# Kernel tuning notes

Hardware: AMD Instinct MI355X
Metric: run time of the kernel (lower is better)

The kernel has to match this reference:

```python
import math
import jax, jax.numpy as jnp
from jax import lax
import numpy as np

D_MODEL = 1024
BATCH = 8
SEQ = 4096
DEPTH = 4

GRID_W = 64
CTX_LEN = 256
EPS = 1e-6

MLA_HEADS = 4
MLA_Q_LORA = 256
MLA_KV_LORA = 128
MLA_NOPE = 128
MLA_ROPE = 64
MLA_V = 128
MLA_WIDTH = MLA_HEADS * MLA_V
MLA_SCALE = (MLA_NOPE + MLA_ROPE) ** -0.5
ROPE_BASE = 10000.0
Q_BLOCK = 128

CM_GROUPS = 4
CM_WIDTH = 256
CM_GROUP_DIM = CM_WIDTH // CM_GROUPS
CM_CHUNK = 128

SSD_WIDTH = 256
SSD_HEAD_DIM = 64
SSD_HEADS = SSD_WIDTH // SSD_HEAD_DIM
SSD_GROUPS = 2
SSD_STATE = 128
SSD_CONV = 3
SSD_CHUNK = 128
SSD_CONV_DIM = SSD_WIDTH + 2 * SSD_GROUPS * SSD_STATE

MIX_WIDTH = MLA_WIDTH + CM_WIDTH + SSD_WIDTH
D_FF = 4 * D_MODEL

IN_PARTS = [MLA_Q_LORA, MLA_KV_LORA, MLA_ROPE, 2 * CM_WIDTH, SSD_WIDTH, SSD_CONV_DIM, 2 * SSD_HEADS]
IN_WIDTH = sum(IN_PARTS)
IN_SPLIT_IDX = [int(i) for i in np.cumsum(IN_PARTS)[:-1]]


def rmsnorm(x, g):
    xf = x.astype(jnp.float32)
    y = xf * lax.rsqrt(jnp.mean(xf * xf, axis=-1, keepdims=True) + EPS)
    return (y * g.astype(jnp.float32)).astype(x.dtype)


def layernorm(x, g):
    xf = x.astype(jnp.float32)
    mu = jnp.mean(xf, axis=-1, keepdims=True)
    var = jnp.mean(jnp.square(xf - mu), axis=-1, keepdims=True)
    return ((xf - mu) * lax.rsqrt(var + EPS) * g.astype(jnp.float32)).astype(x.dtype)


def modulate(h, shift, scale):
    return h * (1 + scale) + shift


def split_projection(p):
    return jnp.split(p, IN_SPLIT_IDX, axis=-1)


def axial_rope_angles(n_tokens):
    rows_n = n_tokens // GRID_W
    row = jnp.repeat(jnp.arange(rows_n, dtype=jnp.float32), GRID_W)
    col = jnp.tile(jnp.arange(GRID_W, dtype=jnp.float32), rows_n)
    axis_dim = MLA_ROPE // 2
    inv_freq = ROPE_BASE ** (-jnp.arange(0, axis_dim, 2, dtype=jnp.float32) / axis_dim)
    return row[:, None] * inv_freq, col[:, None] * inv_freq


def rotate_half(x, ang):
    x1, x2 = jnp.split(x, 2, axis=-1)
    cos = jnp.cos(ang)[None, :, None, :].astype(x.dtype)
    sin = jnp.sin(ang)[None, :, None, :].astype(x.dtype)
    return jnp.concatenate([x1 * cos - x2 * sin, x1 * sin + x2 * cos], axis=-1)


def apply_axial_rope(x, ang_row, ang_col):
    xr, xc = jnp.split(x, 2, axis=-1)
    return jnp.concatenate([rotate_half(xr, ang_row), rotate_half(xc, ang_col)], axis=-1)


def mla_q(x_q, g_q, w_uq):
    b, l, _ = x_q.shape
    q = (rmsnorm(x_q, g_q) @ w_uq).reshape(b, l, MLA_HEADS, MLA_NOPE + MLA_ROPE)
    return q[..., :MLA_NOPE], q[..., MLA_NOPE:]


def mla_kv(x_kv, x_kr, g_kv, w_ukv):
    b, l, _ = x_kv.shape
    kv = (rmsnorm(x_kv, g_kv) @ w_ukv).reshape(b, l, MLA_HEADS, MLA_NOPE + MLA_V)
    return kv[..., :MLA_NOPE], x_kr[:, :, None, :], kv[..., MLA_NOPE:]


def join_heads(nope, rope):
    rope = jnp.broadcast_to(rope, nope.shape[:-1] + (MLA_ROPE,))
    return jnp.concatenate([nope, rope], axis=-1)


def softmax_attend(q, k, v):
    s = jnp.einsum('bqhd,bkhd->bhqk', q, k).astype(jnp.float32) * MLA_SCALE
    p = jax.nn.softmax(s, axis=-1).astype(v.dtype)
    return jnp.einsum('bhqk,bkhd->bqhd', p, v)


def blocked_attention(q, k, v):
    b, l, h, d = q.shape
    nb = l // Q_BLOCK
    qb = q.reshape(b, nb, Q_BLOCK, h, d).transpose(1, 0, 2, 3, 4)
    o = lax.map(lambda blk: softmax_attend(blk, k, v), qb)
    return o.transpose(1, 0, 2, 3, 4).reshape(b, l, h * v.shape[-1])


def chunk_token_mlp(x_cm, g_norm, w_s, b_s):
    b, l, _ = x_cm.shape
    u, v = jnp.split(jax.nn.gelu(x_cm), 2, axis=-1)
    v = layernorm(v, g_norm).reshape(b, l // CM_CHUNK, CM_CHUNK, CM_GROUPS, CM_GROUP_DIM)
    v = jnp.einsum('gts,bcsgd->bctgd', w_s, v) + b_s.T[:, :, None]
    return u * v.reshape(b, l, CM_WIDTH)


def depthwise_conv(x, w, bias):
    ch = x.shape[-1]
    y = lax.conv_general_dilated(x, w[:, None, :], window_strides=(1,),
                                 padding=[(SSD_CONV // 2, SSD_CONV // 2)],
                                 dimension_numbers=('NWC', 'WIO', 'NWC'),
                                 feature_group_count=ch)
    return y + bias


def segsum(a):
    t = a.shape[-1]
    x = jnp.broadcast_to(a[..., None], a.shape + (t,))
    x = jnp.where(jnp.tril(jnp.ones((t, t), dtype=bool), -1), x, 0.0)
    xs = jnp.cumsum(x, axis=-2)
    return jnp.where(jnp.tril(jnp.ones((t, t), dtype=bool), 0), xs, -jnp.inf)


def ssd_chunked_scan(x, a, bm, cm, init_state, want_y):
    b, l, h, p = x.shape
    nc = l // SSD_CHUNK
    x = x.reshape(b, nc, SSD_CHUNK, h, p)
    bm = bm.reshape(b, nc, SSD_CHUNK, h, -1)
    cm = cm.reshape(b, nc, SSD_CHUNK, h, -1)
    a = a.reshape(b, nc, SSD_CHUNK, h).transpose(0, 3, 1, 2)
    a_cum = jnp.cumsum(a, axis=-1)
    decay_to_end = jnp.exp(a_cum[..., -1:] - a_cum).transpose(0, 2, 3, 1)[..., None]
    chunk_states = jnp.einsum('bclhn,bclhp->bchpn', bm * decay_to_end, x)
    states = jnp.concatenate([init_state[:, None], chunk_states], axis=1)
    chunk_decay = jnp.exp(segsum(jnp.pad(a_cum[..., -1], ((0, 0), (0, 0), (1, 0)))))
    states = jnp.einsum('bhzc,bchpn->bzhpn', chunk_decay, states)
    final_state = states[:, -1]
    if not want_y:
        return None, final_state
    scores = jnp.einsum('bclhn,bcshn->bhcls', cm, bm) * jnp.exp(segsum(a))
    y_diag = jnp.einsum('bhcls,bcshp->bclhp', scores, x)
    decay_from_start = jnp.exp(a_cum).transpose(0, 2, 3, 1)[..., None]
    y_off = jnp.einsum('bclhn,bchpn->bclhp', cm * decay_from_start, states[:, :-1])
    return (y_diag + y_off).reshape(b, l, h, p), final_state


def flip_seq(t, rev):
    return jnp.flip(t, axis=1) if rev else t


def ssd_mixer(z, xbc, dt_raw, conv_w, conv_b, dt_bias, a_log, d_skip, g_norm, init_states, want_y):
    b, l, _ = xbc.shape
    f32 = jnp.float32
    xbc = jax.nn.silu(depthwise_conv(xbc, conv_w, conv_b)).astype(f32)
    xs, bm, cm = jnp.split(xbc, [SSD_WIDTH, SSD_WIDTH + SSD_GROUPS * SSD_STATE], axis=-1)
    xs = xs.reshape(b, l, SSD_HEADS, SSD_HEAD_DIM)
    rep = SSD_HEADS // SSD_GROUPS
    bm = jnp.repeat(bm.reshape(b, l, SSD_GROUPS, SSD_STATE), rep, axis=2)
    cm = jnp.repeat(cm.reshape(b, l, SSD_GROUPS, SSD_STATE), rep, axis=2)
    dt = jax.nn.softplus(dt_raw.astype(f32).reshape(b, l, 2, SSD_HEADS) + dt_bias.astype(f32))
    a = -jnp.exp(a_log.astype(f32))
    d = d_skip.astype(f32)
    ys, finals = [], []
    for direction in range(2):
        rev = direction == 1
        dt_d = flip_seq(dt[:, :, direction], rev)
        x_d = flip_seq(xs, rev)
        y_d, fin = ssd_chunked_scan(x_d * dt_d[..., None], dt_d * a[direction],
                                    flip_seq(bm, rev), flip_seq(cm, rev),
                                    init_states[direction].astype(f32), want_y)
        finals.append(fin)
        if want_y:
            ys.append(flip_seq(y_d, rev) + d[direction][:, None] * xs)
    final_states = jnp.stack(finals)
    if not want_y:
        return None, final_states
    y = (ys[0] + ys[1]).reshape(b, l, SSD_WIDTH).astype(z.dtype)
    return rmsnorm(y * jax.nn.silu(z), g_norm), final_states


def sq_relu_mlp(h, w1, w2):
    return jnp.square(jax.nn.relu(h @ w1)) @ w2


def setup_inputs(seed: int = 0) -> dict:
    key = jax.random.key(seed)
    ks = jax.random.split(key, 32)
    f32 = jnp.float32

    def nrm(k, shape, scale):
        return jax.random.normal(k, shape, f32) * scale

    def gain(k, shape):
        return 1.0 + 0.05 * jax.random.normal(k, shape, f32)

    dt0 = jnp.exp(jax.random.uniform(ks[20], (DEPTH, 2, SSD_HEADS), f32, math.log(1e-3), math.log(1e-1)))
    return {
        'x': nrm(ks[0], (BATCH, SEQ, D_MODEL), 1.0),
        'c': nrm(ks[1], (BATCH, D_MODEL), 1.0),
        'ctx': nrm(ks[2], (BATCH, CTX_LEN, D_MODEL), 1.0),
        'c_ctx': nrm(ks[3], (D_MODEL,), 1.0),
        'w_ada': nrm(ks[4], (DEPTH, D_MODEL, 6 * D_MODEL), 0.5 * D_MODEL ** -0.5),
        'b_ada': nrm(ks[5], (DEPTH, 6 * D_MODEL), 0.02),
        'g_pre_mix': gain(ks[6], (DEPTH, D_MODEL)),
        'g_post_mix': gain(ks[7], (DEPTH, D_MODEL)),
        'g_pre_ff': gain(ks[8], (DEPTH, D_MODEL)),
        'g_post_ff': gain(ks[9], (DEPTH, D_MODEL)),
        'w_in': nrm(ks[10], (DEPTH, D_MODEL, IN_WIDTH), D_MODEL ** -0.5),
        'g_q': gain(ks[11], (DEPTH, MLA_Q_LORA)),
        'w_uq': nrm(ks[12], (DEPTH, MLA_Q_LORA, MLA_HEADS * (MLA_NOPE + MLA_ROPE)), MLA_Q_LORA ** -0.5),
        'g_kv': gain(ks[13], (DEPTH, MLA_KV_LORA)),
        'w_ukv': nrm(ks[14], (DEPTH, MLA_KV_LORA, MLA_HEADS * (MLA_NOPE + MLA_V)), MLA_KV_LORA ** -0.5),
        'cm_norm_g': gain(ks[15], (DEPTH, CM_WIDTH)),
        'cm_w_s': nrm(ks[16], (DEPTH, CM_GROUPS, CM_CHUNK, CM_CHUNK), CM_CHUNK ** -0.5),
        'cm_b_s': 1.0 + nrm(ks[17], (DEPTH, CM_GROUPS, CM_CHUNK), 0.02),
        'ssd_conv_w': nrm(ks[18], (DEPTH, SSD_CONV, SSD_CONV_DIM), SSD_CONV ** -0.5),
        'ssd_conv_b': nrm(ks[19], (DEPTH, SSD_CONV_DIM), 0.02),
        'ssd_dt_bias': dt0 + jnp.log(-jnp.expm1(-dt0)),
        'ssd_a_log': jnp.log(jax.random.uniform(ks[21], (DEPTH, 2, SSD_HEADS), f32, 1.0, 16.0)),
        'ssd_d': gain(ks[22], (DEPTH, 2, SSD_HEADS)),
        'ssd_norm_g': gain(ks[23], (DEPTH, SSD_WIDTH)),
        'w_out': nrm(ks[24], (DEPTH, MIX_WIDTH, D_MODEL), MIX_WIDTH ** -0.5),
        'w_ff1': nrm(ks[25], (DEPTH, D_MODEL, D_FF), D_MODEL ** -0.5),
        'w_ff2': nrm(ks[26], (DEPTH, D_FF, D_MODEL), D_FF ** -0.5),
    }


def reference(x, c, ctx, c_ctx, w_ada, b_ada, g_pre_mix, g_post_mix, g_pre_ff, g_post_ff,
              w_in, g_q, w_uq, g_kv, w_ukv, cm_norm_g, cm_w_s, cm_b_s,
              ssd_conv_w, ssd_conv_b, ssd_dt_bias, ssd_a_log, ssd_d, ssd_norm_g,
              w_out, w_ff1, w_ff2):
    b, n_lat, _ = x.shape
    n_ctx = ctx.shape[1]
    ang_row, ang_col = axial_rope_angles(n_lat)
# ... rest of the reference not shown
```

## Files before the change

kernel.hip:

```cpp
#include <hip/hip_runtime.h>
#include <hip/hip_cooperative_groups.h>
#include <cstdio>
namespace cg = cooperative_groups;

#define DI __device__ __forceinline__
typedef unsigned short u16;
using bf16x8 = __attribute__((ext_vector_type(8))) short;
using s16x4 = __attribute__((ext_vector_type(4))) short;
using f32x16 = __attribute__((ext_vector_type(16))) float;
using u32x4 = __attribute__((ext_vector_type(4))) unsigned;
using u32x2 = __attribute__((ext_vector_type(2))) unsigned;
using f32x4 = __attribute__((ext_vector_type(4))) float;
typedef __bf16 bf2_t __attribute__((ext_vector_type(2)));
typedef float f2_t __attribute__((ext_vector_type(2)));
#define MFMA(a, b, c) __builtin_amdgcn_mfma_f32_32x32x16_bf16((a), (b), (c), 0, 0, 0)

constexpr int NB = 8, SEQ = 4096, CTX = 256, SP = 4352, T = NB * SP, D = 1024, DFF = 4096;
constexpr int NIN = 1992, NINP = 2048, NCH = 34, DEPTH = 4;
constexpr int NTHR = 512;
constexpr int VT = 256;
constexpr int VSMEM = 75 * 1024;
constexpr int SMEM_BYTES = 2 * VSMEM;
constexpr float EPS = 1e-6f;

struct Params {
  const float *x, *c, *ctx, *c_ctx, *w_ada, *b_ada, *g_pre_mix, *g_post_mix, *g_pre_ff, *g_post_ff, *w_in, *g_q, *w_uq,
      *g_kv, *w_ukv, *cm_norm_g, *cm_w_s, *cm_b_s, *conv_w, *conv_b, *dt_bias, *a_log, *ssd_d, *ssd_norm_g, *w_out,
      *w_ff1, *w_ff2;
  float* out;
  u16 *wt_in, *wt_uq, *wt_ukv, *wt_out, *wt_ff1, *wt_ff2, *wsb;
  float *mod, *ropetab, *atot, *xctx;
  u16 *P, *Q, *Kn, *Kr, *Vt, *Hd;
  u16* Y;
  float* dtraw;
  u16* H;
  float* CS;
  u16* F;
  float* ytmp;
};

DI int ltid() { int t = threadIdx.x; asm volatile("" : "+v"(t)); return t; }
DI int lbid() { int t = blockIdx.x; asm volatile("" : "+s"(t)); return t; }
DI int crow(int e, int h) { return (e & 3) + 8 * (e >> 2) + 4 * h; }
DI unsigned pack2(float a, float b) {
  f2_t v = {a, b};
  bf2_t r = __builtin_convertvector(v, bf2_t);
  return __builtin_bit_cast(unsigned, r);
}
DI u16 f2bf(float a) { return (u16)(pack2(a, 0.f) & 0xffffu); }
DI float bf2f(u16 v) { return __uint_as_float(((unsigned)v) << 16); }
DI float bflo(unsigned w) { return __uint_as_float(w << 16); }
DI float bfhi(unsigned w) { return __uint_as_float(w & 0xffff0000u); }
DI bf16x8 pack8(float a0, float a1, float a2, float a3, float a4, float a5, float a6, float a7) {
  u32x4 u;
  u.x = pack2(a0, a1); u.y = pack2(a2, a3); u.z = pack2(a4, a5); u.w = pack2(a6, a7);
  return __builtin_bit_cast(bf16x8, u);
}
DI float wave_sum(float v) {
#pragma unroll
  for (int o = 32; o > 0; o >>= 1) v += __shfl_xor(v, o);
  return v;
}
DI float silu_f(float y) { return y * __builtin_amdgcn_rcpf(1.f + __expf(-y)); }
DI float gelu_f(float x) {
  float u = 0.7978845608028654f * (x + 0.044715f * x * x * x);
  float t = 1.f - 2.f * __builtin_amdgcn_rcpf(1.f + __expf(2.f * u));
  return 0.5f * x * (1.f + t);
}
DI float softplus_f(float x) { return x > 20.f ? x : log1pf(__expf(x)); }
DI float uw(const u32x4& v, int i) {
  unsigned w = (i >> 1) == 0 ? v.x : (i >> 1) == 1 ? v.y : (i >> 1) == 2 ? v.z : v.w;
  return (i & 1) ? bfhi(w) : bflo(w);
}

template <bool HAS_T, class ElemF, class StoreF, class StoreTF, class UseTF>
DI void gemm_tile(const u16* __restrict__ A, int lda, const u16* __restrict__ Bt, int ldb, int K, int m0, int n0,
                  char* smem, ElemF elem, StoreF store, StoreTF storeT, UseTF useT) {
  constexpr int LS = 72;
  constexpr int STAGE = 2 * 256 * LS;
  u16* base = (u16*)smem;
  const int tid = ltid(), lane = tid & 63, wid = tid >> 6, wm = wid >> 2, wn = wid & 3, r = lane & 31, h = lane >> 5;
  f32x16 acc[4][2];
#pragma unroll
  for (int i = 0; i < 4; ++i)
#pragma unroll
    for (int j = 0; j < 2; ++j)
#pragma unroll
      for (int e = 0; e < 16; ++e) acc[i][j][e] = 0.f;
  u32x4 ra[4], rb[4];
  const int lrow = tid >> 3, lcp = (tid & 7) * 8;
  const u16* ga = A + (size_t)(m0 + lrow) * lda + lcp;
  const u16* gb = Bt + (size_t)(n0 + lrow) * ldb + lcp;
  const int wofs = lrow * LS + lcp;
  const int aofs = (wm * 128 + r) * LS + h * 8;
  const int bofs = 256 * LS + (wn * 64 + r) * LS + h * 8;
#define GLOAD(kt_)                                                           \
  _Pragma("unroll") for (int i = 0; i < 4; ++i) {                            \
    ra[i] = *(const u32x4*)(ga + (size_t)(64 * i) * lda + (kt_) * 64);       \
    rb[i] = *(const u32x4*)(gb + (size_t)(64 * i) * ldb + (kt_) * 64);       \
  }
#define SWRITE(st_)                                                          \
  _Pragma("unroll") for (int i = 0; i < 4; ++i) {                            \
    *(u32x4*)((st_) + wofs + 64 * i * LS) = ra[i];                           \
    *(u32x4*)((st_) + 256 * LS + wofs + 64 * i * LS) = rb[i];                \
  }
#define FREAD(dst_, st_, kk_)                                                                      \
  _Pragma("unroll") for (int i = 0; i < 4; ++i) af[dst_][i] = *(const bf16x8*)((st_) + aofs + i * 32 * LS + (kk_) * 16); \
  _Pragma("unroll") for (int j = 0; j < 2; ++j) bfr[dst_][j] = *(const bf16x8*)((st_) + bofs + j * 32 * LS + (kk_) * 16);
#define MMAS(src_)                                                           \
  _Pragma("unroll") for (int i = 0; i < 4; ++i)                              \
  _Pragma("unroll") for (int j = 0; j < 2; ++j) acc[i][j] = MFMA(bfr[src_][j], af[src_][i], acc[i][j]);
  const int nk = K >> 6;
  bf16x8 af[2][4], bfr[2][2];
  GLOAD(0);
  __syncthreads();
  SWRITE(base);
  if (nk > 1) { GLOAD(1); }
  __syncthreads();
  FREAD(0, base, 0);
  for (int kt = 0; kt < nk; ++kt) {
    u16* cur = base + (kt & 1) * STAGE;
// ... 62 lines not shown
DI int xcd_tile(int it, int ntiles, int skip_tail = 0) {
  const int b = lbid(), g = gridDim.x;
  const int local = (b >> 3) + it * (g >> 3);
  const int per = ntiles >> 3;
  return local < per - skip_tail ? (b & 7) * per + local : -1;
}

DI void conv_tile(const float* __restrict__ src, int K, int N, u16* __restrict__ dst, const float* __restrict__ scale,
                  int tk, int tn, char* smem) {
  float* tile = (float*)smem;
  const int tid = ltid(), tx = tid & 63, ty = tid >> 6;
  const int k0 = tk * 64, n0 = tn * 64;
  __syncthreads();
#pragma unroll 4
  for (int i = 0; i < 8; ++i) {
    int kr = ty + 8 * i;
    float v = 0.f;
    if (n0 + tx < N) v = src[(size_t)(k0 + kr) * N + n0 + tx];
    if (scale) v *= scale[k0 + kr];
    tile[kr * 65 + tx] = v;
  }
  __syncthreads();
#pragma unroll 4
  for (int i = 0; i < 8; ++i) {
    int nr = ty + 8 * i;
    dst[(size_t)(n0 + nr) * K + k0 + tx] = f2bf(tile[tx * 65 + nr]);
  }
}

DI void convert_weights(const float* src, int K, int N, int Npad, u16* dst, const float* scale, char* smem) {
  const int tks = K / 64, tns = Npad / 64;
  for (int t = lbid(); t < tks * tns; t += gridDim.x) conv_tile(src, K, N, dst, scale, t / tns, t % tns, smem);
}

DI void prologue_phase(const Params& p, char* smem) {
  float* sc = (float*)smem;
  float* red = sc + 9 * 1024;
  const int tid = ltid();
  for (int i = tid; i < 9 * 1024; i += NTHR) {
    int j = i >> 10, k = i & 1023;
    float v = j < 8 ? p.c[j * 1024 + k] : p.c_ctx[k];
    sc[i] = v / (1.f + __expf(-v));
  }
  __syncthreads();
  for (int task = lbid(); task < DEPTH * 96; task += gridDim.x) {
    const int l = task / 96, n0 = (task % 96) * 64, nn = tid & 63, kq = tid >> 6;
    float acc[9];
#pragma unroll
    for (int j = 0; j < 9; ++j) acc[j] = 0.f;
    const float* w = p.w_ada + ((size_t)l * 1024 + kq * 128) * 6144 + n0 + nn;
    const float* scq = sc + kq * 128;
#pragma unroll 4
    for (int k = 0; k < 128; ++k) {
      float wv = w[(size_t)k * 6144];
#pragma unroll
      for (int j = 0; j < 9; ++j) acc[j] += scq[j * 1024 + k] * wv;
    }
#pragma unroll
    for (int j = 0; j < 9; ++j) red[(kq * 9 + j) * 64 + nn] = acc[j];
    __syncthreads();
    for (int idx = tid; idx < 576; idx += NTHR) {
      int j = idx >> 6, n2 = idx & 63;
      float s = p.b_ada[l * 6144 + n0 + n2];
#pragma unroll
      for (int q = 0; q < 8; ++q) s += red[(q * 9 + j) * 64 + n2];
      p.mod[(size_t)(l * 9 + j) * 6144 + n0 + n2] = s;
    }
    __syncthreads();
  }
  if (lbid() == gridDim.x - 1) {
    for (int i = tid; i < 64 * 16; i += NTHR) {
      int pos = i >> 4, j = i & 15;
      float inv_freq = exp2f(-(float)(2 * j) / 32.f * 13.287712379549449f);
      float ang = (float)pos * inv_freq;
      float k = rintf(ang * 0.15915494309189535f);
      float red2 = fmaf(-k, 6.2831854820251465f, ang);
      red2 = fmaf(-k, -1.7484555314695172e-07f, red2);
      p.ropetab[2 * i] = __cosf(red2);
      p.ropetab[2 * i + 1] = __sinf(red2);
    }
  }
}

DI void ew_phase(const Params& p, int layer, int kind) {
  const int tid = ltid(), lane = tid & 63, wid = __builtin_amdgcn_readfirstlane(tid >> 6);
  const bool has_branch = !(kind == 0 && layer == 0);
  const bool src_in = (layer == 0 && kind <= 1);
  const bool store_x = has_branch;
  const int blayer = (kind == 1) ? layer : (kind == 0 ? layer - 1 : DEPTH - 1);
  const float* gpost = (kind == 1) ? p.g_post_mix + blayer * D : p.g_post_ff + (blayer < 0 ? 0 : blayer) * D;
  const int gate_off = (kind == 1) ? 2 * D : 5 * D;
  const float* gpre = (kind == 0) ? p.g_pre_mix + layer * D : p.g_pre_ff + (kind == 1 ? layer : 0) * D;
  const int shift_off = (kind == 0) ? 0 : 3 * D, scale_off = (kind == 0) ? D : 4 * D;
  const float* xl = src_in ? p.x : p.out;
  const float* xc = src_in ? p.ctx : p.xctx;
  for (int rg = lbid(); rg < T / 8; rg += gridDim.x) {
    const int row = rg * 8 + wid;
    const int b = row / SP, s = row - b * SP;
    const bool lat = s < SEQ;
    if ((kind == 2 || (kind == 1 && layer == DEPTH - 1)) && !lat) continue;
    const size_t xoff = lat ? ((size_t)(b * SEQ + s) * D) : ((size_t)(b * CTX + s - SEQ) * D);
    const unsigned long long msk = lat ? ~0ull : 0ull;
    const float* xs = (const float*)(((unsigned long long)xl & msk) | ((unsigned long long)xc & ~msk)) + xoff;
    float* xd = (float*)(((unsigned long long)p.out & msk) | ((unsigned long long)p.xctx & ~msk)) + xoff;
    const int mi = lat ? b : 8;
    f32x4 xv[4];
#pragma unroll
    for (int i = 0; i < 4; ++i) xv[i] = *(const f32x4*)(xs + lane * 4 + 256 * i);
    if (has_branch) {
      const float* modb = p.mod + (size_t)(blayer * 9 + mi) * 6144 + gate_off;
      f32x4 yv[4];
      const u16* ysrc = (kind == 1) ? p.Y : p.F;
#pragma unroll
      for (int i = 0; i < 4; ++i) {
        u32x2 w = *(const u32x2*)(ysrc + (size_t)row * D + lane * 4 + 256 * i);
        yv[i] = f32x4{bflo(w.x), bfhi(w.x), bflo(w.y), bfhi(w.y)};
      }
      float ss = 0.f;
#pragma unroll
      for (int i = 0; i < 4; ++i) ss += yv[i].x * yv[i].x + yv[i].y * yv[i].y + yv[i].z * yv[i].z + yv[i].w * yv[i].w;
      ss = wave_sum(ss);
      const float rstd = rsqrtf(ss * (1.f / D) + EPS);
#pragma unroll
      for (int i = 0; i < 4; ++i) {
        const int col = lane * 4 + 256 * i;
        f32x4 g = *(const f32x4*)(gpost + col);
        f32x4 gt = *(const f32x4*)(modb + col);
        xv[i].x += gt.x * (yv[i].x * rstd * g.x);
        xv[i].y += gt.y * (yv[i].y * rstd * g.y);
        xv[i].z += gt.z * (yv[i].z * rstd * g.z);
        xv[i].w += gt.w * (yv[i].w * rstd * g.w);
      }
      if (store_x) {
#pragma unroll
        for (int i = 0; i < 4; ++i) *(f32x4*)(xd + lane * 4 + 256 * i) = xv[i];
      }
    }
    if (kind != 2) {
      const float* modl = p.mod + (size_t)(layer * 9 + mi) * 6144;
      float ss = 0.f;
#pragma unroll
      for (int i = 0; i < 4; ++i) ss += xv[i].x * xv[i].x + xv[i].y * xv[i].y + xv[i].z * xv[i].z + xv[i].w * xv[i].w;
      ss = wave_sum(ss);
      const float rstd = rsqrtf(ss * (1.f / D) + EPS);
#pragma unroll
      for (int i = 0; i < 4; ++i) {
        const int col = lane * 4 + 256 * i;
        f32x4 g = *(const f32x4*)(gpre + col);
        f32x4 sh = *(const f32x4*)(modl + shift_off + col);
        f32x4 sc = *(const f32x4*)(modl + scale_off + col);
        float h0 = xv[i].x * rstd * g.x * (1.f + sc.x) + sh.x;
        float h1 = xv[i].y * rstd * g.y * (1.f + sc.y) + sh.y;
        float h2 = xv[i].z * rstd * g.z * (1.f + sc.z) + sh.z;
        float h3 = xv[i].w * rstd * g.w * (1.f + sc.w) + sh.w;
        u32x2 w;
        w.x = pack2(h0, h1);
        w.y = pack2(h2, h3);
        *(u32x2*)(p.H + (size_t)row * D + col) = w;
      }
    }
  }
}

DI void row_rstd(const u16* __restrict__ base, int ld, int ncols, int m0, float* rs) {
  const int tid = ltid(), row = tid >> 1, half = tid & 1;
  const int per = ncols / 2;
  const u16* ptr = base + (size_t)(m0 + row) * ld + half * per;
  float ss = 0.f;
  for (int i = 0; i < per; i += 8) {
    u32x4 v = *(const u32x4*)(ptr + i);
#pragma unroll
    for (int e = 0; e < 8; ++e) {
      float f = uw(v, e);
      ss += f * f;
    }
  }
  ss += __shfl_xor(ss, 1);
  if (half == 0) rs[row] = rsqrtf(ss / (float)ncols + EPS);
}

DI void qkv_tasks(const Params& p, char* smem) {
  float* rs = (float*)(smem + 2 * 2 * 256 * 72 * 2);
  const int MT = T / 256;
  auto noT = [](int, int, u32x4) {};
  auto neverT = [](int) { return false; };
  for (int t = lbid(); t < MT * 3; t += gridDim.x) {
    const int tm = t / 3, tn = t % 3, m0 = tm * 256;
    __syncthreads();
    row_rstd(p.P, NINP, 256, m0, rs);
    const bool lat = (m0 % SP) < SEQ;
    const int s0 = m0 % SP;
    gemm_tile<false>(
        p.P, NINP, p.wt_uq, 256, 256, m0, tn * 256, smem,
        [&](int mb, int nb, f32x16& acc, int r, int h) {
          const int rowl = mb - m0 + r;
          const float sc = rs[rowl];
#pragma unroll
          for (int e = 0; e < 16; ++e) acc[e] *= sc;
          const int cb = nb % 192;
          if (lat && cb >= 128) {
            const int s = s0 + rowl;
            const int pos = (cb == 128) ? (s >> 6) : (s & 63);
#pragma unroll
            for (int e = 0; e < 8; ++e) {
              const int j = crow(e, h);
              const float cs = p.ropetab[2 * (pos * 16 + j)], sn = p.ropetab[2 * (pos * 16 + j) + 1];
              const float x1 = acc[e], x2 = acc[e + 8];
              acc[e] = x1 * cs - x2 * sn;
              acc[e + 8] = x1 * sn + x2 * cs;
            }
          }
        },
        [&](int row, int col, u32x4 v) { *(u32x4*)(p.Q + (size_t)row * 768 + col) = v; }, noT, neverT);
  }
  for (int t = lbid(); t < MT * 4; t += gridDim.x) {
    const int tm = t / 4, tn = t % 4, m0 = tm * 256;
    const int b = m0 / SP, s0 = m0 % SP;
    const bool lat = s0 < SEQ;
    __syncthreads();
    row_rstd(p.P + 256, NINP, 128, m0, rs);
    if (tn == 0) {
      for (int idx = ltid(); idx < 256 * 32; idx += NTHR) {
        const int rowl = idx >> 5, q = idx & 31, blk = q >> 4, j = q & 15;
        const u16* src = p.P + (size_t)(m0 + rowl) * NINP + 384 + blk * 32 + j;
        float x1 = bf2f(src[0]), x2 = bf2f(src[16]);
        float o1 = x1, o2 = x2;
        if (lat) {
          const int s = s0 + rowl;
          const int pos = blk == 0 ? (s >> 6) : (s & 63);
          const float cs = p.ropetab[2 * (pos * 16 + j)], sn = p.ropetab[2 * (pos * 16 + j) + 1];
          o1 = x1 * cs - x2 * sn;
          o2 = x1 * sn + x2 * cs;
        }
        u16* dst = p.Kr + (size_t)(m0 + rowl) * 64 + blk * 32 + j;
        dst[0] = f2bf(o1);
        dst[16] = f2bf(o2);
      }
    }
    const int n0 = tn * 256;
    u16* vbase = p.Vt + (size_t)(b * 4 + tn) * 128 * SP + s0;
    gemm_tile<true>(
        p.P + 256, NINP, p.wt_ukv, 128, 128, m0, n0, smem,
        [&](int mb, int nb, f32x16& acc, int r, int h) {
// ... 167 lines not shown
        p.atot[((size_t)bc * 2 + 0) * 4 + hh] = c0[127];
        p.atot[((size_t)bc * 2 + 1) * 4 + hh] = s1[0];
      }
    }
    __syncthreads();
    const ConvW cwx = load_convw(p, layer, hh * 64 + (tid & 7) * 8);
#pragma unroll 4
    for (int i = 0; i < 4; ++i) {
      const int id = tid + VT * i, t = id >> 3, cp = id & 7;
      float v[8];
      conv8(p, cwx, row0 + t, hh * 64 + cp * 8, cPrev || t > 0, cNext || t < 127, v);
      const float f0 = w0[t], f1 = w1[t];
#pragma unroll
      for (int e = 0; e < 8; ++e) {
        xsT0[(cp * 8 + e) * 136 + t] = f2bf(v[e] * f0);
        xsT1[(cp * 8 + e) * 136 + t] = f2bf(v[e] * f1);
      }
    }
    const ConvW cwb = load_convw(p, layer, 256 + g * 128 + (tid & 15) * 8);
#pragma unroll 4
    for (int i = 0; i < 8; ++i) {
      const int id = tid + VT * i, t = id >> 4, cp = id & 15;
      float v[8];
      conv8(p, cwb, row0 + t, 256 + g * 128 + cp * 8, cPrev || t > 0, cNext || t < 127, v);
#pragma unroll
      for (int e = 0; e < 8; ++e) BT[(cp * 8 + e) * 136 + t] = f2bf(v[e]);
    }
    __syncthreads();
#pragma unroll
    for (int d = 0; d < 2; ++d) {
      const u16* xsT = d ? xsT1 : xsT0;
#pragma unroll
      for (int pb = 0; pb < 2; ++pb) {
        f32x16 acc;
#pragma unroll
        for (int e = 0; e < 16; ++e) acc[e] = 0.f;
#pragma unroll
        for (int kk = 0; kk < 8; ++kk) {
          bf16x8 a = *(const bf16x8*)(xsT + (pb * 32 + r) * 136 + kk * 16 + h * 8);
          bf16x8 bb = *(const bf16x8*)(BT + (wid * 32 + r) * 136 + kk * 16 + h * 8);
          acc = MFMA(a, bb, acc);
        }
        float* dst = p.CS + ((((size_t)bc * 2 + d) * 4 + hh) * 64 + pb * 32) * 128 + wid * 32 + r;
#pragma unroll
        for (int e = 0; e < 16; ++e) dst[(size_t)crow(e, h) * 128] = acc[e];
      }
    }
  }
}

DI void ssd_scan_phase(const Params& p) {
  const int total = NB * 2 * 4 * 8192;
  for (int idx = lbid() * NTHR + ltid(); idx < total; idx += gridDim.x * NTHR) {
    const int e = idx & 8191, hh = (idx >> 13) & 3, d = (idx >> 15) & 1, b = idx >> 16;
    float st = 0.f;
#pragma unroll 2
    for (int i = 0; i < NCH; ++i) {
      int c;
      if (d == 0) c = i < 2 ? 32 + i : i - 2;
      else c = i < 2 ? 33 - i : 33 - i;
      const size_t bc = (size_t)b * NCH + c;
      float* ptr = p.CS + ((bc * 2 + d) * 4 + hh) * 8192 + e;
      const float v = *ptr;
      const float dec = __expf(p.atot[(bc * 2 + d) * 4 + hh]);
      *ptr = st;
      st = dec * st + v;
    }
  }
}

template <int G>
DI float ssd_s3_group(const Params& p, int layer, int bc, bool cPrev, bool cNext, u16* Bg, u16* xsT, float* arr, int tid) {
  f32x16 y[4];
#pragma unroll
  for (int i = 0; i < 4; ++i)
#pragma unroll
    for (int e = 0; e < 16; ++e) y[i][e] = 0.f;
  const int lane = tid & 63, wid = tid >> 6, r = lane & 31, h = lane >> 5;
  const int l = wid * 32 + r;
  const int row0 = bc * 128;
  __syncthreads();
  ssd_dt_arrays(p, layer, row0, 2 * G + (tid >> 7), tid & 127, arr + (tid >> 7) * 768);
  const ConvW cwc = load_convw(p, layer, 512 + G * 128 + (tid & 15) * 8);
#pragma unroll 2
  for (int i = 0; i < 8; ++i) {
    const int id = tid + VT * i, t = id >> 4, cp = id & 15;
    float v[8];
    conv8(p, cwc, row0 + t, 512 + G * 128 + cp * 8, cPrev || t > 0, cNext || t < 127, v);
    *(bf16x8*)(Bg + t * 136 + cp * 8) = pack8(v[0], v[1], v[2], v[3], v[4], v[5], v[6], v[7]);
  }
  const ConvW cwx = load_convw(p, layer, G * 128 + (tid & 15) * 8);
#pragma unroll 2
  for (int i = 0; i < 8; ++i) {
    const int id = tid + VT * i, t = id >> 4, cp = id & 15;
    float v[8];
    conv8(p, cwx, row0 + t, G * 128 + cp * 8, cPrev || t > 0, cNext || t < 127, v);
#pragma unroll
    for (int e = 0; e < 8; ++e) xsT[(cp * 8 + e) * 136 + t] = f2bf(v[e]);
  }
  __syncthreads();
  ssd_cum_arrays(tid & 127, arr + (tid >> 7) * 768);
  bf16x8 cf[8];
#pragma unroll
  for (int kk = 0; kk < 8; ++kk) cf[kk] = *(const bf16x8*)(Bg + l * 136 + kk * 16 + h * 8);
  __syncthreads();
  const ConvW cwb = load_convw(p, layer, 256 + G * 128 + (tid & 15) * 8);
#pragma unroll 2
  for (int i = 0; i < 8; ++i) {
    const int id = tid + VT * i, t = id >> 4, cp = id & 15;
    float v[8];
    conv8(p, cwb, row0 + t, 256 + G * 128 + cp * 8, cPrev || t > 0, cNext || t < 127, v);
    *(bf16x8*)(Bg + t * 136 + cp * 8) = pack8(v[0], v[1], v[2], v[3], v[4], v[5], v[6], v[7]);
  }
  __syncthreads();
  float ss = 0.f;
#pragma unroll 1
  for (int hd2 = 0; hd2 < 2; ++hd2) {
    const int hh = 2 * G + hd2;
    const float* ah = arr + hd2 * 768;
    const float c0l = ah[256 + l], s1l = ah[384 + l];
    f32x16 y[2];
#pragma unroll
    for (int i = 0; i < 2; ++i)
#pragma unroll
      for (int e = 0; e < 16; ++e) y[i][e] = 0.f;
#pragma unroll 1
    for (int sb = 0; sb < 4; ++sb) {
      f32x16 gt;
#pragma unroll
      for (int e = 0; e < 16; ++e) gt[e] = 0.f;
#pragma unroll
      for (int kk = 0; kk < 8; ++kk) {
        bf16x8 a = *(const bf16x8*)(Bg + (sb * 32 + r) * 136 + kk * 16 + h * 8);
        gt = MFMA(a, cf[kk], gt);
      }
      f32x16 wv;
#pragma unroll
      for (int e = 0; e < 16; ++e) {
        const int s = sb * 32 + crow(e, h);
        const float a0 = (l >= s) ? (c0l - ah[256 + s]) : -1e30f;
        const float a1 = (l <= s) ? (s1l - ah[384 + s]) : -1e30f;
        const float f = __expf(a0) * ah[s] + __expf(a1) * ah[128 + s];
        wv[e] = gt[e] * f;
      }
      bf16x8 wp0 = pack8(wv[0], wv[1], wv[2], wv[3], wv[4], wv[5], wv[6], wv[7]);
      bf16x8 wp1 = pack8(wv[8], wv[9], wv[10], wv[11], wv[12], wv[13], wv[14], wv[15]);
#pragma unroll
      for (int pb = 0; pb < 2; ++pb) {
        const u16* xrow = xsT + (hd2 * 64 + pb * 32 + r) * 136 + sb * 32 + 4 * h;
        s16x4 lo0 = *(const s16x4*)(xrow), hi0 = *(const s16x4*)(xrow + 8);
        s16x4 lo1 = *(const s16x4*)(xrow + 16), hi1 = *(const s16x4*)(xrow + 24);
        bf16x8 a0 = __builtin_shufflevector(lo0, hi0, 0, 1, 2, 3, 4, 5, 6, 7);
        bf16x8 a1 = __builtin_shufflevector(lo1, hi1, 0, 1, 2, 3, 4, 5, 6, 7);
        y[pb] = MFMA(a0, wp0, y[pb]);
        y[pb] = MFMA(a1, wp1, y[pb]);
      }
    }
#pragma unroll 1
    for (int d = 0; d < 2; ++d) {
      const float el = __expf(d == 0 ? c0l : s1l);
#pragma unroll
      for (int pb = 0; pb < 2; ++pb) {
        const float* srow = p.CS + ((((size_t)bc * 2 + d) * 4 + hh) * 64 + pb * 32 + r) * 128 + h * 8;
        f32x16 tmp;
#pragma unroll
        for (int e = 0; e < 16; ++e) tmp[e] = 0.f;
#pragma unroll
        for (int kk = 0; kk < 8; ++kk) {
          f32x4 s0 = *(const f32x4*)(srow + kk * 16), s1 = *(const f32x4*)(srow + kk * 16 + 4);
          bf16x8 a = pack8(s0.x, s0.y, s0.z, s0.w, s1.x, s1.y, s1.z, s1.w);
          tmp = MFMA(a, cf[kk], tmp);
        }
#pragma unroll
        for (int e = 0; e < 16; ++e) y[pb][e] += el * tmp[e];
      }
    }
    const float dsk = p.ssd_d[layer * 8 + hh] + p.ssd_d[layer * 8 + 4 + hh];
#pragma unroll
    for (int pb = 0; pb < 2; ++pb) {
#pragma unroll
      for (int q4 = 0; q4 < 4; ++q4) {
        const int cl = hd2 * 64 + pb * 32 + 8 * q4 + 4 * h;
        const int ch0 = G * 128 + cl;
        u32x2 zw = *(const u32x2*)(p.P + (size_t)(row0 + l) * NINP + 960 + ch0);
        f32x4 o;
        o.x = (y[pb][4 * q4] + dsk * bf2f(xsT[(cl + 0) * 136 + l])) * silu_f(bflo(zw.x));
        o.y = (y[pb][4 * q4 + 1] + dsk * bf2f(xsT[(cl + 1) * 136 + l])) * silu_f(bfhi(zw.x));
        o.z = (y[pb][4 * q4 + 2] + dsk * bf2f(xsT[(cl + 2) * 136 + l])) * silu_f(bflo(zw.y));
        o.w = (y[pb][4 * q4 + 3] + dsk * bf2f(xsT[(cl + 3) * 136 + l])) * silu_f(bfhi(zw.y));
        ss += o.x * o.x + o.y * o.y + o.z * o.z + o.w * o.w;
// ... 104 lines not shown
  for (int task = lbid(); task < NB * 4 * 17; task += gridDim.x) {
    int b, hd, qt;
    if (task < 512) {
      qt = task & 15; hd = (task >> 4) & 3; b = task >> 6;
    } else {
      const int t2 = task - 512;
      qt = 16; hd = t2 & 3; b = t2 >> 2;
    }
    const int koff = (qt < 16) ? 0 : SEQ;
    const int nkt = ((qt < 16) ? SP : CTX) / 64;
    const int qrow = b * SP + qt * 256 + wid * 32 + r;
    bf16x8 qf[1];
#pragma unroll
    for (int kk = 0; kk < 1; ++kk) qf[kk] = *(const bf16x8*)(p.Q + (size_t)qrow * 768 + hd * 192 + kk * 16 + h * 8);
#pragma unroll
    for (int kk = 1; kk < 12; ++kk)
      *(bf16x8*)(qs + (kk - 1) * 512) = *(const bf16x8*)(p.Q + (size_t)qrow * 768 + hd * 192 + kk * 16 + h * 8);
    f32x16 o[4];
#pragma unroll
    for (int i = 0; i < 4; ++i)
#pragma unroll
      for (int e = 0; e < 16; ++e) o[i][e] = 0.f;
    bf16x8 pf[4];
#pragma unroll
    for (int i = 0; i < 4; ++i)
#pragma unroll
      for (int e = 0; e < 8; ++e) pf[i][e] = 0;
    float m_run = -1e30f, l_run = 0.f;
    u32x4 kn[2], kr[1], vv[2];
    const u16* knb = p.Kn + ((size_t)(b * SP + koff) + (tid >> 4)) * 512 + hd * 128 + (tid & 15) * 8;
    const u16* krb = p.Kr + ((size_t)(b * SP + koff) + (tid >> 3)) * 64 + (tid & 7) * 8;
    const u16* vb = p.Vt + ((size_t)(b * 4 + hd) * 128 + (tid >> 3)) * SP + koff + (tid & 7) * 8;
#pragma unroll
    for (int i = 0; i < 2; ++i) kn[i] = *(const u32x4*)(knb + (size_t)(32 * i) * 512);
    kr[0] = *(const u32x4*)(krb);
#pragma unroll
    for (int i = 0; i < 2; ++i) vv[i] = *(const u32x4*)(vb + (size_t)(64 * i) * SP);
    for (int kt = 0; kt < nkt; ++kt) {
      u16* Vs = Vs0 + (kt & 1) * (128 * 68);
      __syncthreads();
#pragma unroll
      for (int i = 0; i < 2; ++i) *(u32x4*)(Ks + ((tid >> 4) + 32 * i) * 200 + (tid & 15) * 8) = kn[i];
      *(u32x4*)(Ks + (tid >> 3) * 200 + 128 + (tid & 7) * 8) = kr[0];
#pragma unroll
      for (int i = 0; i < 2; ++i) {
        u16* dst = Vs + ((tid >> 3) + 64 * i) * 68 + (tid & 7) * 8;
        *(u32x2*)dst = u32x2{vv[i].x, vv[i].y};
        *(u32x2*)(dst + 4) = u32x2{vv[i].z, vv[i].w};
      }
      __syncthreads();
      {
        const size_t ko = (size_t)(kt + 1 < nkt ? kt + 1 : kt) * 64;
#pragma unroll
        for (int i = 0; i < 2; ++i) kn[i] = *(const u32x4*)(knb + (ko + 32 * i) * 512);
        kr[0] = *(const u32x4*)(krb + ko * 64);
#pragma unroll
        for (int i = 0; i < 2; ++i) vv[i] = *(const u32x4*)(vb + (size_t)(64 * i) * SP + ko);
      }
      __builtin_amdgcn_sched_barrier(0);
      if (late && kt > 0) attn_pv(Vs0 + ((kt - 1) & 1) * (128 * 68), pf, o, r, h);
      {
        f32x16 st[2];
        attn_qk(Ks, qf, qs, st, r, h);
        attn_softmax(st, o, pf, m_run, l_run, sc);
      }
      if (!late) attn_pv(Vs, pf, o, r, h);
    }
    if (late) attn_pv(Vs0 + ((nkt - 1) & 1) * (128 * 68), pf, o, r, h);
    const float ltot = l_run + __shfl_xor(l_run, 32);
    const float inv = 1.f / ltot;
    u16* orow = p.H + (size_t)qrow * D + hd * 128;
#pragma unroll
    for (int db = 0; db < 4; ++db)
#pragma unroll
      for (int q4 = 0; q4 < 4; ++q4) {
        u32x2 w;
        w.x = pack2(o[db][4 * q4] * inv, o[db][4 * q4 + 1] * inv);
        w.y = pack2(o[db][4 * q4 + 2] * inv, o[db][4 * q4 + 3] * inv);
        *(u32x2*)(orow + db * 32 + 8 * q4 + 4 * h) = w;
      }
  }
}

constexpr int NPHASE = 1 + DEPTH * 9 + 1;

DI void run_phase(const Params& p, int ph, char* smem) {
  if (ph == 0) { prologue_phase(p, smem); return; }
  if (ph == NPHASE - 1) { ew_phase(p, DEPTH, 2); return; }
  const int layer = (ph - 1) / 9, sub = (ph - 1) % 9;
  const bool last = layer == DEPTH - 1;
  const int MT = T / 256;
  auto noT = [](int, int, u32x4) {};
  auto neverT = [](int) { return false; };
  switch (sub) {
    case 0: {
      ew_phase(p, layer, 0);
      convert_weights(p.w_in + (size_t)layer * D * NIN, D, NIN, NINP, p.wt_in, nullptr, smem);
      convert_weights(p.w_uq + (size_t)layer * 256 * 768, 256, 768, 768, p.wt_uq, p.g_q + layer * 256, smem);
      convert_weights(p.w_ukv + (size_t)layer * 128 * 1024, 128, 1024, 1024, p.wt_ukv, p.g_kv + layer * 128, smem);
      convert_weights(p.w_out + (size_t)layer * D * D, D, D, D, p.wt_out, nullptr, smem);
      for (int i = lbid() * NTHR + ltid(); i < 4 * 128 * 128; i += gridDim.x * NTHR)
        p.wsb[i] = f2bf(p.cm_w_s[(size_t)layer * 65536 + i]);
    } break;
    case 1: {
      for (int it = 0;; ++it) {
        const int t = xcd_tile(it, MT * 8);
        if (t < 0) break;
        const int tm = t >> 3, tn = t & 7;
        gemm_tile<false>(
            p.H, D, p.wt_in, D, D, tm * 256, tn * 256, smem,
            [&](int mb, int nb, f32x16& acc, int r, int h) {
              if (nb == 1984) {
                f32x4 v = {acc[0], acc[1], acc[2], acc[3]};
                *(f32x4*)(p.dtraw + (size_t)(mb + r) * 8 + 4 * h) = v;
              }
            },
            [&](int row, int col, u32x4 v) { *(u32x4*)(p.P + (size_t)row * NINP + col) = v; }, noT, neverT);
      }
    } break;
    case 2: {
      qkv_tasks(p, smem);
      cm_tasks(p, layer, smem);
      ssd_s1_tasks(p, layer, smem);
    } break;
    case 3: ssd_scan_phase(p); break;
    case 4: {
      attn_tasks(p, smem);
#ifdef PROBE_ATTN
      __syncthreads();
      attn_tasks(p, smem);
#endif
      ssd_s3_tasks(p, layer, smem);
#ifdef PROBE_S3
      __syncthreads();
      ssd_s3_tasks(p, layer, smem);
#endif
    } break;
    case 5: {
      for (int it = 0;; ++it) {
        const int t = xcd_tile(it, MT * 4, last ? 4 : 0);
        if (t < 0) break;
        const int tm = t >> 2, tn = t & 3;
        gemm_tile<false>(
            p.H, D, p.wt_out, D, D, tm * 256, tn * 256, smem, [](int, int, f32x16&, int, int) {},
            [&](int row, int col, u32x4 v) { *(u32x4*)(p.Y + (size_t)row * D + col) = v; }, noT, neverT);
      }
    } break;
    case 6: {
      ew_phase(p, layer, 1);
      convert_weights(p.w_ff1 + (size_t)layer * D * DFF, D, DFF, DFF, p.wt_ff1, nullptr, smem);
      convert_weights(p.w_ff2 + (size_t)layer * DFF * D, DFF, D, D, p.wt_ff2, nullptr, smem);
    } break;
    case 7: {
      for (int it = 0;; ++it) {
        const int t = xcd_tile(it, MT * 16, last ? 16 : 0);
        if (t < 0) break;
        const int tm = t >> 4, tn = t & 15;
        gemm_tile<false>(
            p.H, D, p.wt_ff1, D, D, tm * 256, tn * 256, smem,
            [](int, int, f32x16& acc, int, int) {
#pragma unroll
              for (int e = 0; e < 16; ++e) {
                float v = fmaxf(acc[e], 0.f);
                acc[e] = v * v;
              }
            },
            [&](int row, int col, u32x4 v) { *(u32x4*)(p.Hd + (size_t)row * DFF + col) = v; }, noT, neverT);
      }
    } break;
    case 8: {
      for (int it = 0;; ++it) {
        const int t = xcd_tile(it, MT * 4, last ? 4 : 0);
        if (t < 0) break;
        const int tm = t >> 2, tn = t & 3;
        gemm_tile<false>(
            p.Hd, DFF, p.wt_ff2, DFF, DFF, tm * 256, tn * 256, smem, [](int, int, f32x16&, int, int) {},
            [&](int row, int col, u32x4 v) { *(u32x4*)(p.F + (size_t)row * D + col) = v; }, noT, neverT);
      }
    } break;
  }
}

__global__ void __launch_bounds__(NTHR, 2) mega_kernel(Params p, int ph_begin, int ph_end) {
  extern __shared__ __attribute__((aligned(16))) char smem[];
  cg::grid_group grid = cg::this_grid();
  for (int ph = ph_begin; ph < ph_end; ++ph) {
    run_phase(p, ph, smem);
#ifdef PROBE_MASK
    if (ph > 0 && ph < NPHASE - 1 && ((PROBE_MASK >> ((ph - 1) % 9)) & 1)) {
      grid.sync();
      run_phase(p, ph, smem);
    }
#endif
    if (ph + 1 < ph_end) grid.sync();
  }
}

extern "C" void kernel_launch(void* const* d_in, const int* in_sizes, int n_in, void* d_out, int out_size, void* d_ws,
                              size_t ws_size, hipStream_t stream) {
  Params p{};
  const float* const* in = (const float* const*)d_in;
  p.x = in[0]; p.c = in[1]; p.ctx = in[2]; p.c_ctx = in[3]; p.w_ada = in[4]; p.b_ada = in[5];
  p.g_pre_mix = in[6]; p.g_post_mix = in[7]; p.g_pre_ff = in[8]; p.g_post_ff = in[9]; p.w_in = in[10];
  p.g_q = in[11]; p.w_uq = in[12]; p.g_kv = in[13]; p.w_ukv = in[14]; p.cm_norm_g = in[15]; p.cm_w_s = in[16];
  p.cm_b_s = in[17]; p.conv_w = in[18]; p.conv_b = in[19]; p.dt_bias = in[20]; p.a_log = in[21]; p.ssd_d = in[22];
  p.ssd_norm_g = in[23]; p.w_out = in[24]; p.w_ff1 = in[25]; p.w_ff2 = in[26];
  p.out = (float*)d_out;
  char* ws = (char*)d_ws;
  size_t off = 0;
  auto take = [&](size_t bytes) { char* q = ws + off; off += (bytes + 255) & ~(size_t)255; return q; };
  p.wt_in = (u16*)take((size_t)NINP * D * 2);
  p.wt_uq = (u16*)take((size_t)768 * 256 * 2);
  p.wt_ukv = (u16*)take((size_t)1024 * 128 * 2);
  p.wt_out = (u16*)take((size_t)D * D * 2);
  p.wt_ff1 = (u16*)take((size_t)DFF * D * 2);
  p.wt_ff2 = (u16*)take((size_t)D * DFF * 2);
  p.wsb = (u16*)take((size_t)4 * 128 * 128 * 2);
  p.mod = (float*)take((size_t)DEPTH * 9 * 6144 * 4);
  p.ropetab = (float*)take((size_t)64 * 16 * 2 * 4);
  p.atot = (float*)take((size_t)NB * NCH * 2 * 4 * 4);
  p.xctx = (float*)take((size_t)NB * CTX * D * 4);
  char* r1 = take((size_t)T * DFF * 2);
  p.Hd = (u16*)r1;
  p.Y = (u16*)r1;
  {
    size_t o2 = 0;
    p.P = (u16*)(r1 + o2); o2 += (size_t)T * NINP * 2;
    p.Q = (u16*)(r1 + o2); o2 += (size_t)T * 768 * 2;
    p.Kn = (u16*)(r1 + o2); o2 += (size_t)T * 512 * 2;
    p.Kr = (u16*)(r1 + o2); o2 += (size_t)T * 64 * 2;
    p.Vt = (u16*)(r1 + o2); o2 += (size_t)NB * 4 * 128 * SP * 2;
    p.dtraw = (float*)(r1 + o2); o2 += (size_t)T * 8 * 4;
  }
  p.H = (u16*)take((size_t)T * D * 2);
  p.CS = (float*)take((size_t)NB * NCH * 2 * 4 * 8192 * 4);
  p.F = (u16*)p.CS;
  p.ytmp = (float*)take((size_t)T * 256 * 4);
  if (off > ws_size) {
    fprintf(stderr, "workspace too small: need %zu have %zu\n", off, ws_size);
    return;
  }
  static int grid_blocks = 0;
  if (!grid_blocks) {
    int dev = 0, cus = 0, per_cu = 0;
    hipGetDevice(&dev);
    hipDeviceGetAttribute(&cus, hipDeviceAttributeMultiprocessorCount, dev);
    hipFuncSetAttribute((const void*)mega_kernel, hipFuncAttributeMaxDynamicSharedMemorySize, SMEM_BYTES);
    hipOccupancyMaxActiveBlocksPerMultiprocessor(&per_cu, mega_kernel, NTHR, SMEM_BYTES);
    if (per_cu < 1) per_cu = 1;
    if (per_cu > 1) per_cu = 1;
    grid_blocks = cus * per_cu;
  }
  int pb = 0, pe = NPHASE;
  void* args[] = {&p, &pb, &pe};
  hipError_t e = hipLaunchCooperativeKernel((void*)mega_kernel, dim3(grid_blocks), dim3(NTHR), args, SMEM_BYTES, stream);
  if (e != hipSuccess) fprintf(stderr, "cooperative launch failed: %s (grid %d)\n", hipGetErrorString(e), grid_blocks);
}
```

Measured before the change: 9.320 ms.

## Fuse elementwise norm phases into GEMM epilogues with per-row-tile counters

Replaces the separate grid-synced elementwise/residual phases after the output projection and FF2 GEMMs. Per-row-tile atomic counters now signal when a 256-row tile is complete, and blocks pull work from an atomic queue to start the norm/residual rows as soon as their tile is ready. Next-layer weight conversion is interleaved into the same queue. This removes two grid barriers per layer and overlaps the conversion and elementwise work with GEMM tails. The cost is spin-waiting, atomic traffic, a memset per launch, and less unrolling in the SSD conv loops.

```diff
diff --git a/kernel.hip b/kernel.hip
--- a/kernel.hip
+++ b/kernel.hip
@@ -37,6 +37,7 @@
   float* CS;
   u16* F;
   float* ytmp;
+  int* cnt;
 };
 
 DI int ltid() { int t = threadIdx.x; asm volatile("" : "+v"(t)); return t; }
@@ -265,8 +266,7 @@
   }
 }
 
-DI void ew_phase(const Params& p, int layer, int kind) {
-  const int tid = ltid(), lane = tid & 63, wid = __builtin_amdgcn_readfirstlane(tid >> 6);
+DI void ew_row(const Params& p, int layer, int kind, int row, int lane) {
   const bool has_branch = !(kind == 0 && layer == 0);
   const bool src_in = (layer == 0 && kind <= 1);
   const bool store_x = has_branch;
@@ -277,11 +277,9 @@
   const int shift_off = (kind == 0) ? 0 : 3 * D, scale_off = (kind == 0) ? D : 4 * D;
   const float* xl = src_in ? p.x : p.out;
   const float* xc = src_in ? p.ctx : p.xctx;
-  for (int rg = lbid(); rg < T / 8; rg += gridDim.x) {
-    const int row = rg * 8 + wid;
     const int b = row / SP, s = row - b * SP;
     const bool lat = s < SEQ;
-    if ((kind == 2 || (kind == 1 && layer == DEPTH - 1)) && !lat) continue;
+    if ((kind == 2 || (kind == 1 && layer == DEPTH - 1)) && !lat) return;
     const size_t xoff = lat ? ((size_t)(b * SEQ + s) * D) : ((size_t)(b * CTX + s - SEQ) * D);
     const unsigned long long msk = lat ? ~0ull : 0ull;
     const float* xs = (const float*)(((unsigned long long)xl & msk) | ((unsigned long long)xc & ~msk)) + xoff;
@@ -342,6 +340,40 @@
         *(u32x2*)(p.H + (size_t)row * D + col) = w;
       }
     }
+}
+
+DI void ew_phase(const Params& p, int layer, int kind) {
+  const int tid = ltid(), lane = tid & 63, wid = __builtin_amdgcn_readfirstlane(tid >> 6);
+  for (int rg = lbid(); rg < T / 8; rg += gridDim.x) ew_row(p, layer, kind, rg * 8 + wid, lane);
+}
+
+constexpr int CNT_STRIDE = 160;
+DI void tile_done(int* cnt, int tm) {
+  asm volatile("s_waitcnt vmcnt(0)" ::: "memory");
+  __syncthreads();
+  if (ltid() == 0) __hip_atomic_fetch_add(cnt + tm, 1, __ATOMIC_RELEASE, __HIP_MEMORY_SCOPE_AGENT);
+}
+template <class ConvF>
+DI void ew_consume(const Params& p, int* cnt, int need, int layer, int kind, bool skip_ctx, int nconv, ConvF conv,
+                   char* smem) {
+  int* sh = (int*)(smem + SMEM_BYTES - 16);
+  const int tid = ltid(), lane = tid & 63, wid = __builtin_amdgcn_readfirstlane(tid >> 6);
+  for (;;) {
+    __syncthreads();
+    if (tid == 0) *sh = __hip_atomic_fetch_add(cnt + 136, 1, __ATOMIC_RELAXED, __HIP_MEMORY_SCOPE_AGENT);
+    __syncthreads();
+    const int q = *sh;
+    if (q >= nconv + 544) break;
+    if (q < nconv) { conv(q); continue; }
+    const int c = q - nconv, mseq = c >> 2, j = mseq >> 3, bb = mseq & 7, tm = bb * 17 + j;
+    if (skip_ctx && j == 16) continue;
+    if (tid == 0) {
+      while (__hip_atomic_load(cnt + tm, __ATOMIC_ACQUIRE, __HIP_MEMORY_SCOPE_AGENT) < need) __builtin_amdgcn_s_sleep(4);
+    }
+    __syncthreads();
+    const int row0 = tm * 256 + (c & 3) * 64 + wid * 8;
+#pragma unroll 1
+    for (int i = 0; i < 8; ++i) ew_row(p, layer, kind, row0 + i, lane);
   }
 }
 
@@ -675,7 +707,7 @@
   __syncthreads();
   ssd_dt_arrays(p, layer, row0, 2 * G + (tid >> 7), tid & 127, arr + (tid >> 7) * 768);
   const ConvW cwc = load_convw(p, layer, 512 + G * 128 + (tid & 15) * 8);
-#pragma unroll 2
+#pragma unroll 1
   for (int i = 0; i < 8; ++i) {
     const int id = tid + VT * i, t = id >> 4, cp = id & 15;
     float v[8];
@@ -683,7 +715,7 @@
     *(bf16x8*)(Bg + t * 136 + cp * 8) = pack8(v[0], v[1], v[2], v[3], v[4], v[5], v[6], v[7]);
   }
   const ConvW cwx = load_convw(p, layer, G * 128 + (tid & 15) * 8);
-#pragma unroll 2
+#pragma unroll 1
   for (int i = 0; i < 8; ++i) {
     const int id = tid + VT * i, t = id >> 4, cp = id & 15;
     float v[8];
@@ -698,7 +730,7 @@
   for (int kk = 0; kk < 8; ++kk) cf[kk] = *(const bf16x8*)(Bg + l * 136 + kk * 16 + h * 8);
   __syncthreads();
   const ConvW cwb = load_convw(p, layer, 256 + G * 128 + (tid & 15) * 8);
-#pragma unroll 2
+#pragma unroll 1
   for (int i = 0; i < 8; ++i) {
     const int id = tid + VT * i, t = id >> 4, cp = id & 15;
     float v[8];
@@ -969,27 +1001,46 @@
   }
 }
 
-constexpr int NPHASE = 1 + DEPTH * 9 + 1;
+constexpr int NPHASE = 2 + DEPTH * 7;
+
+DI void conv_item_ffn(const Params& p, int layer, int q, char* smem) {
+#pragma unroll 1
+  for (int u = 0; u < 8; ++u) {
+    const int tile = q * 8 + u;
+    if (tile < 1024) conv_tile(p.w_ff1 + (size_t)layer * D * DFF, D, DFF, p.wt_ff1, nullptr, tile >> 6, tile & 63, smem);
+    else conv_tile(p.w_ff2 + (size_t)layer * DFF * D, DFF, D, p.wt_ff2, nullptr, (tile - 1024) >> 4, (tile - 1024) & 15, smem);
+  }
+}
+DI void conv_item_mix(const Params& p, int layer, int q, char* smem) {
+#pragma unroll 1
+  for (int u = 0; u < 8; ++u) {
+    int tile = q * 8 + u;
+    if (tile < 512) { conv_tile(p.w_in + (size_t)layer * D * NIN, D, NIN, p.wt_in, nullptr, tile >> 5, tile & 31, smem); continue; }
+    tile -= 512;
+    if (tile < 48) { conv_tile(p.w_uq + (size_t)layer * 256 * 768, 256, 768, p.wt_uq, p.g_q + layer * 256, tile / 12, tile % 12, smem); continue; }
+    tile -= 48;
+    if (tile < 32) { conv_tile(p.w_ukv + (size_t)layer * 128 * 1024, 128, 1024, p.wt_ukv, p.g_kv + layer * 128, tile >> 4, tile & 15, smem); continue; }
+    tile -= 32;
+    if (tile < 256) { conv_tile(p.w_out + (size_t)layer * D * D, D, D, p.wt_out, nullptr, tile >> 4, tile & 15, smem); continue; }
+    tile -= 256;
+    for (int i = ltid(); i < 4096; i += NTHR) p.wsb[tile * 4096 + i] = f2bf(p.cm_w_s[(size_t)layer * 65536 + tile * 4096 + i]);
+  }
+}
 
 DI void run_phase(const Params& p, int ph, char* smem) {
   if (ph == 0) { prologue_phase(p, smem); return; }
-  if (ph == NPHASE - 1) { ew_phase(p, DEPTH, 2); return; }
-  const int layer = (ph - 1) / 9, sub = (ph - 1) % 9;
-  const bool last = layer == DEPTH - 1;
   const int MT = T / 256;
   auto noT = [](int, int, u32x4) {};
   auto neverT = [](int) { return false; };
+  if (ph == 1) {
+    ew_phase(p, 0, 0);
+    for (int q = lbid(); q < 108; q += gridDim.x) conv_item_mix(p, 0, q, smem);
+    return;
+  }
+  const int layer = (ph - 2) / 7, sub = (ph - 2) % 7;
+  const bool last = layer == DEPTH - 1;
   switch (sub) {
     case 0: {
-      ew_phase(p, layer, 0);
-      convert_weights(p.w_in + (size_t)layer * D * NIN, D, NIN, NINP, p.wt_in, nullptr, smem);
-      convert_weights(p.w_uq + (size_t)layer * 256 * 768, 256, 768, 768, p.wt_uq, p.g_q + layer * 256, smem);
-      convert_weights(p.w_ukv + (size_t)layer * 128 * 1024, 128, 1024, 1024, p.wt_ukv, p.g_kv + layer * 128, smem);
-      convert_weights(p.w_out + (size_t)layer * D * D, D, D, D, p.wt_out, nullptr, smem);
-      for (int i = lbid() * NTHR + ltid(); i < 4 * 128 * 128; i += gridDim.x * NTHR)
-        p.wsb[i] = f2bf(p.cm_w_s[(size_t)layer * 65536 + i]);
-    } break;
-    case 1: {
       for (int it = 0;; ++it) {
         const int t = xcd_tile(it, MT * 8);
         if (t < 0) break;
@@ -1005,25 +1056,18 @@
             [&](int row, int col, u32x4 v) { *(u32x4*)(p.P + (size_t)row * NINP + col) = v; }, noT, neverT);
       }
     } break;
-    case 2: {
+    case 1: {
       qkv_tasks(p, smem);
       cm_tasks(p, layer, smem);
       ssd_s1_tasks(p, layer, smem);
     } break;
-    case 3: ssd_scan_phase(p); break;
+    case 2: ssd_scan_phase(p); break;
+    case 3: {
+      attn_tasks(p, smem);
+      ssd_s3_tasks(p, layer, smem);
+    } break;
     case 4: {
-      attn_tasks(p, smem);
-#ifdef PROBE_ATTN
-      __syncthreads();
-      attn_tasks(p, smem);
-#endif
-      ssd_s3_tasks(p, layer, smem);
-#ifdef PROBE_S3
-      __syncthreads();
-      ssd_s3_tasks(p, layer, smem);
-#endif
-    } break;
-    case 5: {
+      int* cnt = p.cnt + (2 * layer) * CNT_STRIDE;
       for (int it = 0;; ++it) {
         const int t = xcd_tile(it, MT * 4, last ? 4 : 0);
         if (t < 0) break;
@@ -1031,14 +1075,11 @@
         gemm_tile<false>(
             p.H, D, p.wt_out, D, D, tm * 256, tn * 256, smem, [](int, int, f32x16&, int, int) {},
             [&](int row, int col, u32x4 v) { *(u32x4*)(p.Y + (size_t)row * D + col) = v; }, noT, neverT);
-      }
+        tile_done(cnt, tm);
+      }
+      ew_consume(p, cnt, 4, layer, 1, last, 256, [&](int q) { conv_item_ffn(p, layer, q, smem); }, smem);
     } break;
-    case 6: {
-      ew_phase(p, layer, 1);
-      convert_weights(p.w_ff1 + (size_t)layer * D * DFF, D, DFF, DFF, p.wt_ff1, nullptr, smem);
-      convert_weights(p.w_ff2 + (size_t)layer * DFF * D, DFF, D, D, p.wt_ff2, nullptr, smem);
-    } break;
-    case 7: {
+    case 5: {
       for (int it = 0;; ++it) {
         const int t = xcd_tile(it, MT * 16, last ? 16 : 0);
         if (t < 0) break;
@@ -1055,7 +1096,8 @@
             [&](int row, int col, u32x4 v) { *(u32x4*)(p.Hd + (size_t)row * DFF + col) = v; }, noT, neverT);
       }
     } break;
-    case 8: {
+    case 6: {
+      int* cnt = p.cnt + (2 * layer + 1) * CNT_STRIDE;
       for (int it = 0;; ++it) {
         const int t = xcd_tile(it, MT * 4, last ? 4 : 0);
         if (t < 0) break;
@@ -1063,7 +1105,10 @@
         gemm_tile<false>(
             p.Hd, DFF, p.wt_ff2, DFF, DFF, tm * 256, tn * 256, smem, [](int, int, f32x16&, int, int) {},
             [&](int row, int col, u32x4 v) { *(u32x4*)(p.F + (size_t)row * D + col) = v; }, noT, neverT);
-      }
+        tile_done(cnt, tm);
+      }
+      if (last) ew_consume(p, cnt, 4, DEPTH, 2, true, 0, [](int) {}, smem);
+      else ew_consume(p, cnt, 4, layer + 1, 0, false, 108, [&](int q) { conv_item_mix(p, layer + 1, q, smem); }, smem);
     } break;
   }
 }
@@ -1073,12 +1118,6 @@
   cg::grid_group grid = cg::this_grid();
   for (int ph = ph_begin; ph < ph_end; ++ph) {
     run_phase(p, ph, smem);
-#ifdef PROBE_MASK
-    if (ph > 0 && ph < NPHASE - 1 && ((PROBE_MASK >> ((ph - 1) % 9)) & 1)) {
-      grid.sync();
-      run_phase(p, ph, smem);
-    }
-#endif
     if (ph + 1 < ph_end) grid.sync();
   }
 }
@@ -1123,6 +1162,7 @@
   p.CS = (float*)take((size_t)NB * NCH * 2 * 4 * 8192 * 4);
   p.F = (u16*)p.CS;
   p.ytmp = (float*)take((size_t)T * 256 * 4);
+  p.cnt = (int*)take((size_t)2 * DEPTH * CNT_STRIDE * 4);
   if (off > ws_size) {
     fprintf(stderr, "workspace too small: need %zu have %zu\n", off, ws_size);
     return;
@@ -1138,6 +1178,7 @@
     if (per_cu > 1) per_cu = 1;
     grid_blocks = cus * per_cu;
   }
+  hipMemsetAsync(p.cnt, 0, (size_t)2 * DEPTH * CNT_STRIDE * 4, stream);
   int pb = 0, pe = NPHASE;
   void* args[] = {&p, &pb, &pe};
   hipError_t e = hipLaunchCooperativeKernel((void*)mega_kernel, dim3(grid_blocks), dim3(NTHR), args, SMEM_BYTES, stream);
```

New measurement: 9.024 ms. 1.03x faster.
